# Kernel optimization log

Measured on AMD Instinct MI355X. Metric: run time of the kernel, lower is better.

## Reference

```python
"""One post-norm DeepNorm hybrid decoder layer (DEPTH=1).

Residual stream h (BATCH, SEQ, D_MODEL) is the normalised input of every mixer.
Token-mixing sub-layer (parallel branches, Griffin-style gated merge):
  proj = h @ w_in -> [pool channels | SSD z | SSD xBC | SSD dt | 2 gate logits]
  branch A: causal multi-scale average pooling minus identity (windows 2/4/8/16
            on four channel groups, cumulative-sum form), per-group linear map,
            per-channel scale                                  -> D_MODEL wide
  branch B: Mamba-2 SSD (depthwise causal conv on x/B/C, grouped B/C, chunked
            scan, SiLU-gated RMSNorm), projected 2*D_MODEL -> D_MODEL
  merged = sigmoid(g_A) * y_A + sigmoid(g_B) * y_B ; mix = merged @ w_out
  h <- LayerNorm(alpha * h + mix)
Channel mixer: h <- LayerNorm(alpha * h + relu(h @ w_up)^2 @ w_down)
Input x: (BATCH, SEQ, D_MODEL) float32.  Output: (BATCH, SEQ, D_MODEL).
"""
import jax, jax.numpy as jnp
from jax import lax
import numpy as np

D_MODEL = 1024
BATCH = 32
SEQ = 2048
DEPTH = 1

POOL_WIDTH = D_MODEL
POOL_WINDOWS = (2, 4, 8, 16)
POOL_GROUPS = len(POOL_WINDOWS)
POOL_GROUP_WIDTH = POOL_WIDTH // POOL_GROUPS
SSD_EXPAND = 2
SSD_INNER = SSD_EXPAND * D_MODEL
SSD_HEAD_DIM = 64
SSD_HEADS = SSD_INNER // SSD_HEAD_DIM
SSD_GROUPS = 8
SSD_HEADS_PER_GROUP = SSD_HEADS // SSD_GROUPS
SSD_STATE = 128
SSD_CONV = 4
SSD_CHUNK = 256
SSD_CONV_DIM = SSD_INNER + 2 * SSD_GROUPS * SSD_STATE
SSD_NORM_GROUP = SSD_INNER // SSD_GROUPS
D_FF = 4 * D_MODEL
N_BRANCHES = 2
OFF_POOL = POOL_WIDTH
OFF_Z = OFF_POOL + SSD_INNER
OFF_XBC = OFF_Z + SSD_CONV_DIM
OFF_DT = OFF_XBC + SSD_HEADS
IN_PROJ_WIDTH = OFF_DT + N_BRANCHES * D_MODEL
DEEPNORM_ALPHA = (2.0 * DEPTH) ** 0.25
DEEPNORM_BETA = (8.0 * DEPTH) ** -0.25
LN_EPS = 1e-5
RMS_EPS = 1e-5


def layer_norm(x, g, b):
    xf = x.astype(jnp.float32)
    mu = jnp.mean(xf, axis=-1, keepdims=True)
    var = jnp.mean(jnp.square(xf - mu), axis=-1, keepdims=True)
    return ((xf - mu) * lax.rsqrt(var + LN_EPS) * g + b).astype(x.dtype)


def causal_multiscale_pool(u):
    """u (B,S,POOL_WIDTH) -> trailing-window mean minus token, (B,S,G,Cg) f32."""
    bsz, s, _ = u.shape
    uf = u.astype(jnp.float32).reshape(bsz, s, POOL_GROUPS, POOL_GROUP_WIDTH)
    cs = jnp.cumsum(uf, axis=1)
    pos = jnp.arange(1, s + 1, dtype=jnp.float32)
    outs = []
    for gi, w in enumerate(POOL_WINDOWS):
        csg = cs[:, :, gi]
        lag = jnp.pad(csg, ((0, 0), (w, 0), (0, 0)))[:, :s]
        cnt = jnp.minimum(pos, float(w))[None, :, None]
        outs.append((csg - lag) / cnt)
    pooled = jnp.stack(outs, axis=2)
    return pooled - uf


def causal_depthwise_conv(u, w, b):
    """u (B,S,C), w (K,C), b (C,): y_t = sum_k w_k * u_{t-K+1+k} + b."""
    k_width = w.shape[0]
    s = u.shape[1]
    up = jnp.pad(u, ((0, 0), (k_width - 1, 0), (0, 0)))
    y = up[:, 0:s] * w[0]
    for k in range(1, k_width):
        y = y + up[:, k:k + s] * w[k]
    return y + b


def segsum_exp(a):
    """a (..., T) -> L (..., T, T), L[i,j] = exp(sum_{j<k<=i} a_k) for i>=j else 0."""
    t = a.shape[-1]
    cs = jnp.cumsum(a, axis=-1)
    seg = cs[..., :, None] - cs[..., None, :]
    mask = jnp.tril(jnp.ones((t, t), dtype=bool))
    return jnp.exp(jnp.where(mask, seg, -jnp.inf))


def ssd_chunked(xdt, da, bm, cm):
    """Mamba-2 SSD over chunks.
    xdt (B,S,G,R,P) = x*dt ; da (B,S,G,R) = A*dt ; bm, cm (B,S,G,N).
    Returns y (B,S,G,R,P) with h_t = exp(da_t) h_{t-1} + B_t xdt_t^T, y_t = h_t C_t.
    """
    bsz, s = xdt.shape[:2]
    n_chunks = -(-s // SSD_CHUNK)
    pad = n_chunks * SSD_CHUNK - s

    def to_chunks(t):
        t = jnp.pad(t, ((0, 0), (0, pad)) + ((0, 0),) * (t.ndim - 2))
        return t.reshape((bsz, n_chunks, SSD_CHUNK) + t.shape[2:])

    xc, ac, bc, cc = to_chunks(xdt), to_chunks(da), to_chunks(bm), to_chunks(cm)
    a_cs = jnp.cumsum(ac, axis=2)
    lmat = segsum_exp(jnp.moveaxis(ac, 2, -1))
    cb = jnp.einsum('bclgn,bcsgn->bcgls', cc, bc)
    y_diag = jnp.einsum('bcgls,bcgrls,bcsgrp->bclgrp', cb, lmat, xc)
    decay_to_end = jnp.exp(a_cs[:, :, -1:] - a_cs)
    states = jnp.einsum('bclgn,bclgr,bclgrp->bcgrpn', bc, decay_to_end, xc)
    chunk_decay = jnp.exp(a_cs[:, :, -1])

    def step(h, inp):
        s_c, d_c = inp
        return d_c[..., None, None] * h + s_c, h

    h0 = jnp.zeros_like(states[:, 0])
    _, prev = lax.scan(step, h0, (jnp.moveaxis(states, 1, 0), jnp.moveaxis(chunk_decay, 1, 0)))
    prev = jnp.moveaxis(prev, 0, 1)
    y_off = jnp.einsum('bclgn,bcgrpn,bclgr->bclgrp', cc, prev, jnp.exp(a_cs))
    y = (y_diag + y_off).reshape((bsz, n_chunks * SSD_CHUNK) + xdt.shape[2:])
    return y[:, :s]


def hybrid_layer(h, w_in, b_gates, conv_w, conv_b, dt_bias, a_log, d_skip,
                 ssd_norm_w, w_ssd_proj, w_pool_group, pool_scale, w_out,
                 ln1_g, ln1_b, w_up, w_down, ln2_g, ln2_b):
    bsz, s, _ = h.shape
    proj = h @ w_in
    u_pool, z, xbc, dt_raw, gate_logits = jnp.split(
        proj, [OFF_POOL, OFF_Z, OFF_XBC, OFF_DT], axis=-1)
    gates = jax.nn.sigmoid((gate_logits + b_gates).astype(jnp.float32))
    gates = gates.reshape(bsz, s, N_BRANCHES, D_MODEL)

    pooled = causal_multiscale_pool(u_pool)
    y_pool = jnp.einsum('bsgc,gcd->bsgd', pooled, w_pool_group)
    y_pool = y_pool.reshape(bsz, s, POOL_WIDTH) * pool_scale

    xbc = jax.nn.silu(causal_depthwise_conv(xbc, conv_w, conv_b))
    xs, bm, cm = jnp.split(xbc, [SSD_INNER, SSD_INNER + SSD_GROUPS * SSD_STATE], axis=-1)
    xs = xs.astype(jnp.float32).reshape(bsz, s, SSD_GROUPS, SSD_HEADS_PER_GROUP, SSD_HEAD_DIM)
    bm = bm.astype(jnp.float32).reshape(bsz, s, SSD_GROUPS, SSD_STATE)
    cm = cm.astype(jnp.float32).reshape(bsz, s, SSD_GROUPS, SSD_STATE)
    dt = jax.nn.softplus(dt_raw.astype(jnp.float32) + dt_bias)
    dt = dt.reshape(bsz, s, SSD_GROUPS, SSD_HEADS_PER_GROUP)
    a = -jnp.exp(a_log.astype(jnp.float32)).reshape(SSD_GROUPS, SSD_HEADS_PER_GROUP)
    d = d_skip.astype(jnp.float32).reshape(SSD_GROUPS, SSD_HEADS_PER_GROUP)
    y = ssd_chunked(xs * dt[..., None], dt * a, bm, cm) + d[..., None] * xs
    y = y.reshape(bsz, s, SSD_INNER)
    yg = (y * jax.nn.silu(z.astype(jnp.float32))).reshape(bsz, s, SSD_GROUPS, SSD_NORM_GROUP)
    yg = yg * lax.rsqrt(jnp.mean(jnp.square(yg), axis=-1, keepdims=True) + RMS_EPS)
    yg = yg.reshape(bsz, s, SSD_INNER) * ssd_norm_w
    y_ssd = yg.astype(h.dtype) @ w_ssd_proj

    merged = gates[:, :, 0] * y_pool + gates[:, :, 1] * y_ssd
    mix = merged.astype(h.dtype) @ w_out
    h = layer_norm(DEEPNORM_ALPHA * h + mix, ln1_g, ln1_b)

    ff = jnp.square(jax.nn.relu(h @ w_up)) @ w_down
    h = layer_norm(DEEPNORM_ALPHA * h + ff, ln2_g, ln2_b)
    return h


def setup_inputs(seed: int = 0) -> dict:
    key = jax.random.key(seed)
    ks = jax.random.split(key, 20)
    nrm = lambda k, shape: jax.random.normal(k, shape, dtype=jnp.float32)
    x = nrm(ks[0], (BATCH, SEQ, D_MODEL))
    w_in = nrm(ks[1], (DEPTH, D_MODEL, IN_PROJ_WIDTH)) * D_MODEL ** -0.5
    b_gates = 0.1 * nrm(ks[2], (DEPTH, N_BRANCHES * D_MODEL))
    conv_w = nrm(ks[3], (DEPTH, SSD_CONV, SSD_CONV_DIM)) * SSD_CONV ** -0.5
    conv_b = 0.02 * nrm(ks[4], (DEPTH, SSD_CONV_DIM))
    dt0 = jnp.exp(jax.random.uniform(ks[5], (DEPTH, SSD_HEADS), dtype=jnp.float32,
                                     minval=np.log(1e-3), maxval=np.log(1e-1)))
    dt_bias = dt0 + jnp.log(-jnp.expm1(-dt0))
    a_log = jnp.log(jax.random.uniform(ks[6], (DEPTH, SSD_HEADS), dtype=jnp.float32,
                                       minval=1.0, maxval=16.0))
    d_skip = 1.0 + 0.1 * nrm(ks[7], (DEPTH, SSD_HEADS))
    ssd_norm_w = 1.0 + 0.02 * nrm(ks[8], (DEPTH, SSD_INNER))
    w_ssd_proj = nrm(ks[9], (DEPTH, SSD_INNER, D_MODEL)) * SSD_INNER ** -0.5
    w_pool_group = nrm(ks[10], (DEPTH, POOL_GROUPS, POOL_GROUP_WIDTH, POOL_GROUP_WIDTH)) * POOL_GROUP_WIDTH ** -0.5
    pool_scale = 1.0 + 0.02 * nrm(ks[11], (DEPTH, POOL_WIDTH))
    w_out = nrm(ks[12], (DEPTH, D_MODEL, D_MODEL)) * (D_MODEL ** -0.5 * DEEPNORM_BETA)
    ln1_g = 1.0 + 0.02 * nrm(ks[13], (DEPTH, D_MODEL))
    ln1_b = 0.02 * nrm(ks[14], (DEPTH, D_MODEL))
    w_up = nrm(ks[15], (DEPTH, D_MODEL, D_FF)) * D_MODEL ** -0.5
    w_down = nrm(ks[16], (DEPTH, D_FF, D_MODEL)) * (D_FF ** -0.5 * DEEPNORM_BETA)
    ln2_g = 1.0 + 0.02 * nrm(ks[17], (DEPTH, D_MODEL))
    ln2_b = 0.02 * nrm(ks[18], (DEPTH, D_MODEL))
    return {"x": x, "w_in": w_in, "b_gates": b_gates, "conv_w": conv_w, "conv_b": conv_b,
            "dt_bias": dt_bias, "a_log": a_log, "d_skip": d_skip, "ssd_norm_w": ssd_norm_w,
            "w_ssd_proj": w_ssd_proj, "w_pool_group": w_pool_group, "pool_scale": pool_scale,
            "w_out": w_out, "ln1_g": ln1_g, "ln1_b": ln1_b, "w_up": w_up, "w_down": w_down,
            "ln2_g": ln2_g, "ln2_b": ln2_b}


def reference(x, w_in, b_gates, conv_w, conv_b, dt_bias, a_log, d_skip, ssd_norm_w,
              w_ssd_proj, w_pool_group, pool_scale, w_out, ln1_g, ln1_b, w_up, w_down,
              ln2_g, ln2_b):
    h = x
    for layer in range(DEPTH):
        h = hybrid_layer(h, w_in[layer], b_gates[layer], conv_w[layer], conv_b[layer],
                         dt_bias[layer], a_log[layer], d_skip[layer], ssd_norm_w[layer],
                         w_ssd_proj[layer], w_pool_group[layer], pool_scale[layer],
                         w_out[layer], ln1_g[layer], ln1_b[layer], w_up[layer],
                         w_down[layer], ln2_g[layer], ln2_b[layer])
    return h
```

## Files before the change

### kernel.hip

```cpp
#include <hip/hip_runtime.h>
#include <hip/hip_cooperative_groups.h>
#include <cstdio>
namespace cg = cooperative_groups;

#define LAS __attribute__((address_space(3)))
typedef unsigned short bf16_t;
typedef short bf16x8 __attribute__((ext_vector_type(8)));
typedef float f32x4 __attribute__((ext_vector_type(4)));
typedef float f32x2 __attribute__((ext_vector_type(2)));
typedef unsigned u32x4 __attribute__((ext_vector_type(4)));
typedef unsigned u32x2 __attribute__((ext_vector_type(2)));

constexpr int T_TOK = 65536, SEQ = 2048, DM = 1024, DFF = 4096;
constexpr int N1 = 6400;
constexpr int N2 = 3072;
constexpr float ALPHA = 1.189207115002721f;
constexpr float LN_EPS = 1e-5f, RMS_EPS = 1e-5f;
constexpr size_t MiB = 1024ull * 1024ull;
constexpr size_t WS_RA = 0;
constexpr size_t WS_RB = 512 * MiB;
constexpr size_t WS_RC = 768 * MiB;
constexpr size_t WS_DT = 896 * MiB;
constexpr size_t WS_W  = 904 * MiB;
constexpr size_t WS_WIN1 = WS_W;
constexpr size_t WS_WIN2 = WS_WIN1 + (size_t)N1 * 1024 * 2;
constexpr size_t WS_WP   = WS_WIN2 + (size_t)N2 * 1024 * 2;
constexpr size_t WS_WSSD = WS_WP + (size_t)1024 * 256 * 2;
constexpr size_t WS_WOUT = WS_WSSD + (size_t)1024 * 2048 * 2;
constexpr size_t WS_WUP  = WS_WOUT + (size_t)1024 * 1024 * 2;
constexpr size_t WS_WDN  = WS_WUP + (size_t)4096 * 1024 * 2;
constexpr size_t WS_END  = WS_WDN + (size_t)4096 * 1024 * 2;
constexpr int LDS_BYTES = 160000;
constexpr int NPHASE = 11;

struct Params { const float* in[19]; float* out; unsigned char* ws; int ph_lo, ph_hi; };

__device__ __forceinline__ unsigned cvt_pk_bf16(float lo, float hi) { unsigned r; asm volatile("v_cvt_pk_bf16_f32 %0, %1, %2" : "=v"(r) : "v"(lo), "v"(hi)); return r; }
__device__ __forceinline__ float bf_lo(unsigned u) { return __uint_as_float(u << 16); }
__device__ __forceinline__ float bf_hi(unsigned u) { return __uint_as_float(u & 0xffff0000u); }
__device__ __forceinline__ float bf2f(bf16_t b) { return __uint_as_float(((unsigned)b) << 16); }
__device__ __forceinline__ float sigmoidf_(float v) { return __builtin_amdgcn_rcpf(1.0f + __expf(-v)); }
__device__ __forceinline__ float siluf_(float v) { return v * __builtin_amdgcn_rcpf(1.0f + __expf(-v)); }
__device__ __forceinline__ float softplusf_(float v) { return fmaxf(v, 0.f) + log1pf(__expf(-fabsf(v))); }
__device__ __forceinline__ u32x4 pack8(f32x4 a, f32x4 b) { u32x4 w; w.x = cvt_pk_bf16(a[0], a[1]); w.y = cvt_pk_bf16(a[2], a[3]); w.z = cvt_pk_bf16(b[0], b[1]); w.w = cvt_pk_bf16(b[2], b[3]); return w; }
__device__ __forceinline__ void unpack8(u32x4 w, f32x4& a, f32x4& b) { a = (f32x4){bf_lo(w.x), bf_hi(w.x), bf_lo(w.y), bf_hi(w.y)}; b = (f32x4){bf_lo(w.z), bf_hi(w.z), bf_lo(w.w), bf_hi(w.w)}; }

namespace pg8 {
constexpr int BM = 256, BK = 64, HALF = 128, HTB = HALF * BK * 2, STAGE_BYTES = 8 * HTB, NXCD = 8, WGM = 8;
__device__ __forceinline__ int lds_byte(int r, int c) { const int st = (r >> 4) * 2 + (c >> 5), rr = r & 15, cc = c & 31, ob = rr * 64 + cc * 2; return st * 1024 + (ob ^ (((ob >> 9) & 1) << 5)); }
__device__ __forceinline__ void stage_rc(int b, int& R, int& C) { const int st = b / 1024, sb = b % 1024, swz = sb ^ (((sb >> 9) & 1) << 5); R = (st >> 1) * 16 + swz / 64; C = (st & 1) * 32 + (swz % 64) / 2; }
__device__ __forceinline__ int perm32(int rho) { const int n = rho >> 4, i = rho & 15; return 8 * (i >> 2) + 4 * n + (i & 3); }
struct Unit { int pm, pn; };
struct Gemm { const bf16_t* A; const bf16_t* Bt; int M, N, K, lda, ldb, a_pn_bytes; };
struct StaticOrder {
    int nM, nN, nwg, G, c, owner;
    __device__ void init(int M, int N, int G_, int c_, int owner_ = 0) { nM = M / BM; nN = N / BM; nwg = nM * nN; G = G_; c = c_; owner = owner_; }
    __device__ bool next(int i, Unit& u) const {
        if (owner) { const int pm = c + (i / nN) * G; if (pm >= nM) return false; u.pm = pm; u.pn = i % nN; return true; }
        const long L = (long)i * G + c; if (L >= nwg) return false;
        int wgid = (int)L; { const int q = nwg / NXCD, r = nwg % NXCD, xcd = wgid % NXCD, off = wgid / NXCD; wgid = (xcd < r ? xcd * (q + 1) : r * (q + 1) + (xcd - r) * q) + off; }
        const int nig = WGM * nN, gid = wgid / nig, fm = gid * WGM, gsz = (nM - fm) < WGM ? (nM - fm) : WGM;
        u.pm = fm + ((wgid % nig) % gsz); u.pn = (wgid % nig) / gsz; return true;
    }
};

template <int OFF> __device__ __forceinline__ void ds_rd128(bf16x8& dst, unsigned addr) { asm volatile("ds_read_b128 %0, %1 offset:%2" : "=v"(dst) : "v"(addr), "n"(OFF)); }
template <class Epi, bool NARROW = false>
__device__ __forceinline__ void gemm_phase(LAS unsigned char* lds, const Gemm g, const StaticOrder& S, const Epi& E) {
    int tid_l = threadIdx.x; asm volatile("" : "+v"(tid_l));
    const int tid = tid_l, wid = __builtin_amdgcn_readfirstlane(tid >> 6), lane = tid & 63, wr = wid >> 2, wc = wid & 3, fr = lane & 15, fq = lane >> 4;
    const int K = g.K, nt = K / BK;
    unsigned voffA[2], voffB[2];
#pragma unroll
    for (int i = 0; i < 2; ++i) { int R, C; stage_rc(tid * 16 + i * 8192, R, C); const int Rb = Epi::PERM ? ((R & ~31) + perm32(R & 31)) : R;
        voffA[i] = (unsigned)(R * g.lda + C) * 2u; voffB[i] = (unsigned)(Rb * g.ldb + C) * 2u; }
    const size_t kstep = (size_t)(BK * 2);
    const size_t hsA = (size_t)HALF * g.lda * 2, hsB = (size_t)HALF * g.ldb * 2;
// ... 216 lines not shown
#pragma unroll
        for (int ai = 0; ai < 2; ++ai)
#pragma unroll
            for (int m = 0; m < 4; ++m) { bf16_t* rowp = upb + (size_t)(row0 + ai * HALF + m * 16) * DFF + col0;
#pragma unroll
                for (int bj = 0; bj < 2; ++bj) { f32x4 v0 = acc[ai][bj][m][0], v1 = acc[ai][bj][m][1];
#pragma unroll
                    for (int j = 0; j < 4; ++j) { const float a = fmaxf(v0[j], 0.f), b = fmaxf(v1[j], 0.f); v0[j] = a * a; v1[j] = b * b; }
                    *(u32x4*)(rowp + bj * HALF) = pack8(v0, v1); } }
    }
};
struct EpiOut {
    static constexpr bool PERM = true;
    const float* x; bf16_t* v;
    __device__ __forceinline__ void operator()(AccRef acc, const Unit& u, int wr, int wc, int fr, int fq) const {
        const int row0 = u.pm * BM + wr * 64 + fr, col0 = u.pn * BM + wc * 32 + 8 * fq;
#pragma unroll
        for (int ai = 0; ai < 2; ++ai) {
            f32x4 xv[4][2][2];
#pragma unroll
            for (int m = 0; m < 4; ++m)
#pragma unroll
                for (int bj = 0; bj < 2; ++bj)
#pragma unroll
                    for (int n = 0; n < 2; ++n) xv[m][bj][n] = *(const f32x4*)(x + (size_t)(row0 + ai * HALF + m * 16) * DM + col0 + bj * HALF + n * 4);
#pragma unroll
            for (int m = 0; m < 4; ++m) { const size_t off = (size_t)(row0 + ai * HALF + m * 16) * DM + col0;
#pragma unroll
                for (int bj = 0; bj < 2; ++bj) *(u32x4*)(v + off + bj * HALF) = pack8(xv[m][bj][0] * ALPHA + acc[ai][bj][m][0], xv[m][bj][1] * ALPHA + acc[ai][bj][m][1]); }
            asm volatile("" ::: "memory");
        }
    }
};
struct EpiDown {
    static constexpr bool PERM = true;
    const bf16_t* h1b; bf16_t* y;
    __device__ __forceinline__ void operator()(AccRef acc, const Unit& u, int wr, int wc, int fr, int fq) const {
        const int row0 = u.pm * BM + wr * 64 + fr, col0 = u.pn * BM + wc * 32 + 8 * fq;
        u32x4 hw[2][4][2];
#pragma unroll
        for (int ai = 0; ai < 2; ++ai)
#pragma unroll
            for (int m = 0; m < 4; ++m)
#pragma unroll
                for (int bj = 0; bj < 2; ++bj) hw[ai][m][bj] = *(const u32x4*)(h1b + (size_t)(row0 + ai * HALF + m * 16) * DM + col0 + bj * HALF);
#pragma unroll
        for (int ai = 0; ai < 2; ++ai)
#pragma unroll
            for (int m = 0; m < 4; ++m) { const size_t off = (size_t)(row0 + ai * HALF + m * 16) * DM + col0;
#pragma unroll
                for (int bj = 0; bj < 2; ++bj) { f32x4 h0, h1; unpack8(hw[ai][m][bj], h0, h1);
                    *(u32x4*)(y + off + bj * HALF) = pack8(h0 * ALPHA + acc[ai][bj][m][0], h1 * ALPHA + acc[ai][bj][m][1]); } }
    }
};
}

struct TrJob { const float* src; int ld_src, col0, K, ncols, nvalid; bf16_t* dst; int ld_dst; const float* cscale; };
__device__ __forceinline__ int tr_tiles(int K, int ncols) { return (K / 64) * (ncols / 256); }
__device__ __forceinline__ bool tr_pick(const Params& p, int gt, TrJob& J, int& lt) {
    unsigned char* ws = p.ws; const float* w_in = p.in[1];
    bf16_t* win1 = (bf16_t*)(ws + WS_WIN1); bf16_t* win2 = (bf16_t*)(ws + WS_WIN2);
    int base = 0, n;
#define TRJ(SRC, LDS_, COL0, K_, NC, NV, DST, LDD, CS) do { n = tr_tiles((K_), (NC)); if (gt < base + n) { J.src = (SRC); J.ld_src = (LDS_); J.col0 = (COL0); J.K = (K_); J.ncols = (NC); J.nvalid = (NV); J.dst = (DST); J.ld_dst = (LDD); J.cscale = (CS); lt = gt - base; return true; } base += n; } while (0)
    TRJ(w_in, 9248, 3072, 1024, 4096, 4096, win1 + (size_t)2048 * 1024, 1024, nullptr);
    TRJ(p.in[15], 4096, 0, 1024, 4096, 4096, (bf16_t*)(ws + WS_WUP), 1024, nullptr);
    TRJ(p.in[16], 1024, 0, 4096, 1024, 1024, (bf16_t*)(ws + WS_WDN), 4096, nullptr);
    TRJ(w_in, 9248, 1024, 1024, 2048, 2048, win1, 1024, nullptr);
    TRJ(w_in, 9248, 7200, 1024, 2048, 2048, win2 + (size_t)1024 * 1024, 1024, nullptr);
    TRJ(p.in[9], 1024, 0, 2048, 1024, 1024, (bf16_t*)(ws + WS_WSSD), 2048, nullptr);
    TRJ(w_in, 9248, 0, 1024, 1024, 1024, win2, 1024, nullptr);
    TRJ(p.in[12], 1024, 0, 1024, 1024, 1024, (bf16_t*)(ws + WS_WOUT), 1024, nullptr);
    TRJ(w_in, 9248, 7168, 1024, 256, 32, win1 + (size_t)6144 * 1024, 1024, nullptr);
    TRJ(p.in[10], 256, 0, 256, 256, 256, (bf16_t*)(ws + WS_WP), 256, p.in[11]);
    TRJ(p.in[10] + 65536, 256, 0, 256, 256, 256, (bf16_t*)(ws + WS_WP) + 65536, 256, p.in[11] + 256);
    TRJ(p.in[10] + 2 * 65536, 256, 0, 256, 256, 256, (bf16_t*)(ws + WS_WP) + 2 * 65536, 256, p.in[11] + 512);
    TRJ(p.in[10] + 3 * 65536, 256, 0, 256, 256, 256, (bf16_t*)(ws + WS_WP) + 3 * 65536, 256, p.in[11] + 768);
#undef TRJ
    return false;
}
__device__ void phase0(const Params& p, unsigned char* smem) {
    unsigned char* ws = p.ws;
    { const float* __restrict__ x = p.in[0]; bf16_t* __restrict__ xb = (bf16_t*)(ws + WS_RC);
      const size_t nvec = (size_t)T_TOK * DM / 8, stride = (size_t)gridDim.x * blockDim.x;
      for (size_t i = (size_t)blockIdx.x * blockDim.x + threadIdx.x; i < nvec; i += 4 * stride) {
          f32x4 a[4], b[4];
#pragma unroll
          for (int k = 0; k < 4; ++k) { a[k] = *(const f32x4*)(x + (i + k * stride) * 8); b[k] = *(const f32x4*)(x + (i + k * stride) * 8 + 4); }
#pragma unroll
          for (int k = 0; k < 4; ++k) *(u32x4*)(xb + (i + k * stride) * 8) = pack8(a[k], b[k]); } }
    float* t = (float*)smem;
    const int tid = threadIdx.x;
    for (int gt = blockIdx.x; ; gt += gridDim.x) {
        TrJob J; int lt;
        if (!tr_pick(p, gt, J, lt)) break;
        const int tn = J.ncols / 256; const int k0 = (lt / tn) * 64, n0 = (lt % tn) * 256;
        __syncthreads();
        float v[4][8];
#pragma unroll
        for (int sb = 0; sb < 4; ++sb)
#pragma unroll
            for (int i = 0; i < 8; ++i) { const int k = (tid >> 6) + 8 * i, n = n0 + sb * 64 + (tid & 63); const int nc = n < J.nvalid ? n : 0;
                const float ld = J.src[(size_t)(k0 + k) * J.ld_src + J.col0 + nc]; v[sb][i] = n < J.nvalid ? ld : 0.f; }
#pragma unroll
        for (int sb = 0; sb < 4; ++sb) { const float sc = J.cscale ? J.cscale[n0 + sb * 64 + (tid & 63)] : 1.0f;
#pragma unroll
            for (int i = 0; i < 8; ++i) t[(sb * 64 + (tid >> 6) + 8 * i) * 65 + (tid & 63)] = v[sb][i] * sc; }
        __syncthreads();
        const int n = tid >> 3, kk = (tid & 7) * 8;
#pragma unroll
        for (int sb = 0; sb < 4; ++sb) { float e[8];
#pragma unroll
            for (int j = 0; j < 8; ++j) e[j] = t[(sb * 64 + kk + j) * 65 + n];
            u32x4 w; w.x = cvt_pk_bf16(e[0], e[1]); w.y = cvt_pk_bf16(e[2], e[3]); w.z = cvt_pk_bf16(e[4], e[5]); w.w = cvt_pk_bf16(e[6], e[7]);
            *(u32x4*)(J.dst + (size_t)(n0 + sb * 64 + n) * J.ld_dst + k0 + kk) = w; }
// ... 43 lines not shown
              ss += __shfl_xor(ss, 16); ss += __shfl_xor(ss, 8); ss += __shfl_xor(ss, 4); ss += __shfl_xor(ss, 2); ss += __shfl_xor(ss, 1);
              const float rstd = rsqrtf(ss * (1.0f / 256.0f) + RMS_EPS);
              const f32x4 w0 = *(const f32x4*)(norm_w + g * 256 + c0), w1 = *(const f32x4*)(norm_w + g * 256 + c0 + 4);
              u32x4 o; o.x = cvt_pk_bf16(e[0] * rstd * w0[0], e[1] * rstd * w0[1]); o.y = cvt_pk_bf16(e[2] * rstd * w0[2], e[3] * rstd * w0[3]);
              o.z = cvt_pk_bf16(e[4] * rstd * w1[0], e[5] * rstd * w1[1]); o.w = cvt_pk_bf16(e[6] * rstd * w1[2], e[7] * rstd * w1[3]);
              *(u32x4*)(zy + (t0 + tt) * 2048 + g * 256 + c0) = o; }
            __syncthreads();
        }
    }
}


constexpr int SX_STR = 144, SN_STR = 272, SZ_STR = 528;
constexpr int O_XT = 0;
constexpr int O_BT = O_XT + 256 * SX_STR;
constexpr int O_BN = O_BT + 128 * SX_STR;
constexpr int O_CN = O_BN + 64 * SN_STR;
constexpr int O_CB = O_CN + 64 * SN_STR;
constexpr int O_ZT = O_CB + 64 * SN_STR;
constexpr int O_ACS = O_ZT + 64 * SZ_STR;
constexpr int O_DT = O_ACS + 1024;
constexpr int O_WG = O_DT + 1024;
constexpr int O_EA = O_WG + 1024;
constexpr int O_SSQ = O_EA + 1024;
constexpr int O_RSTD = O_SSQ + 2048;
constexpr int O_CW = O_RSTD + 256;
constexpr int O_RSW = O_CW + 5 * 512 * 4;
constexpr int SSD_LDS = O_RSW + 2048;
static_assert(SSD_LDS <= LDS_BYTES, "LDS");
#define MFMA16(a, b, c) __builtin_amdgcn_mfma_f32_16x16x32_bf16((a), (b), (c), 0, 0, 0)

template <int CTRL> __device__ __forceinline__ float dpp_add(float v) { return v + __builtin_bit_cast(float, __builtin_amdgcn_update_dpp(0, __builtin_bit_cast(int, v), CTRL, 0xf, 0xf, false)); }
__device__ __forceinline__ float row16_sum(float v) { v = dpp_add<0xB1>(v); v = dpp_add<0x4E>(v); v = dpp_add<0x124>(v); v = dpp_add<0x128>(v); return v; }
__device__ __forceinline__ f32x4 unpack4(u32x2 w) { return (f32x4){bf_lo(w.x), bf_hi(w.x), bf_lo(w.y), bf_hi(w.y)}; }

__device__ void phase_ssd(const Params& p, LAS unsigned char* sm) {
    unsigned char* ws = p.ws;
    const bf16_t* xbc = (const bf16_t*)(ws + WS_RA); bf16_t* zy = (bf16_t*)(ws + WS_RB); const float* dtb = (const float*)(ws + WS_DT);
    const float* conv_w = p.in[3]; const float* conv_b = p.in[4]; const float* a_log = p.in[6]; const float* d_skip = p.in[7]; const float* norm_w = p.in[8];
    const int tid = threadIdx.x, lane = tid & 63, w = __builtin_amdgcn_readfirstlane(tid >> 6), c = lane & 15, q = lane >> 4;
    const int r = w >> 1, ph = w & 1;
    const int tq = tid >> 7, ch0 = (tid & 127) * 4;
    LAS float* ACS = (LAS float*)(sm + O_ACS); LAS float* DTV = (LAS float*)(sm + O_DT); LAS float* WG = (LAS float*)(sm + O_WG); LAS float* EA = (LAS float*)(sm + O_EA);
    LAS float* SSQ = (LAS float*)(sm + O_SSQ); LAS float* RSTD = (LAS float*)(sm + O_RSTD);
    for (int item = blockIdx.x; item < 256; item += gridDim.x) {
        const int b = item >> 3, g = item & 7;
#define SSD_GCOL(CH) ((CH) < 256 ? g * 256 + (CH) : ((CH) < 384 ? 1792 + g * 128 + (CH) : 2688 + g * 128 + (CH)))
        { const int gcol = SSD_GCOL(ch0);
        __syncthreads();
        if (tq == 0) {
#pragma unroll
            for (int k = 0; k < 4; ++k) *(LAS f32x4*)(sm + O_CW + (k * 512 + ch0) * 4) = *(const f32x4*)(conv_w + k * 4096 + gcol);
            *(LAS f32x4*)(sm + O_CW + (4 * 512 + ch0) * 4) = *(const f32x4*)(conv_b + gcol); }
        __syncthreads(); }
        const float d_r = d_skip[g * 4 + r];
        const float a_w = -__expf(a_log[g * 4 + (w & 3)]);
        const int prow0 = r * 64 + ph * 32 + c;
        const float nw0 = norm_w[g * 256 + prow0], nw1 = norm_w[g * 256 + prow0 + 16];
        f32x4 accH[8][2];
#pragma unroll
        for (int nt = 0; nt < 8; ++nt)
#pragma unroll
            for (int pt = 0; pt < 2; ++pt) accH[nt][pt] = (f32x4){0.f, 0.f, 0.f, 0.f};
        u32x2 raw[19]; u32x4 zr[4]; float dtn = 0.f;
#define SSD_ISSUE(SUBN) do { int sn_ = (SUBN); asm volatile("" : "+s"(sn_)); int tid_ = tid; asm volatile("" : "+v"(tid_)); const int ch_ = (tid_ & 127) * 4; const int gc_ = SSD_GCOL(ch_); \
            const int sl0_ = sn_ * 64 + (tid_ >> 7) * 16 - 3; const bf16_t* rp_ = xbc + ((size_t)b * SEQ + (sl0_ < 0 ? 0 : sl0_)) * 4096 + gc_; \
            _Pragma("unroll") for (int i = 0; i < 19; ++i) { const int sl = sl0_ + i; \
// ... 216 lines not shown
    int tl = threadIdx.x; asm volatile("" : "+v"(tl));
    const int lane = tl & 63, wv = tl >> 6;
    f32x4 gv[4], bv[4];
#pragma unroll
    for (int i = 0; i < 2; ++i) { gv[2 * i] = *(const f32x4*)(gam + lane * 8 + 512 * i); gv[2 * i + 1] = *(const f32x4*)(gam + lane * 8 + 512 * i + 4);
        bv[2 * i] = *(const f32x4*)(bet + lane * 8 + 512 * i); bv[2 * i + 1] = *(const f32x4*)(bet + lane * 8 + 512 * i + 4); }
#pragma unroll 1
    for (int k = 0; k < 8; ++k) { const int row0 = r0 + wv * 32 + k * 4;
        u32x4 rw[4][2];
#pragma unroll
        for (int rr = 0; rr < 4; ++rr)
#pragma unroll
            for (int i = 0; i < 2; ++i) rw[rr][i] = *(const u32x4*)(src + (size_t)(row0 + rr) * DM + lane * 8 + 512 * i);
#pragma unroll
        for (int rr = 0; rr < 4; ++rr) {
            f32x4 v[4]; unpack8(rw[rr][0], v[0], v[1]); unpack8(rw[rr][1], v[2], v[3]);
            float sm = 0.f;
#pragma unroll
            for (int i = 0; i < 4; ++i) sm += (v[i][0] + v[i][1]) + (v[i][2] + v[i][3]);
#pragma unroll
            for (int o = 32; o >= 1; o >>= 1) sm += __shfl_xor(sm, o);
            const float mu = sm * (1.0f / 1024.0f); float q = 0.f;
#pragma unroll
            for (int i = 0; i < 4; ++i) { v[i] -= mu; q += (v[i][0] * v[i][0] + v[i][1] * v[i][1]) + (v[i][2] * v[i][2] + v[i][3] * v[i][3]); }
#pragma unroll
            for (int o = 32; o >= 1; o >>= 1) q += __shfl_xor(q, o);
            const float rstd = rsqrtf(q * (1.0f / 1024.0f) + LN_EPS);
#pragma unroll
            for (int i = 0; i < 2; ++i) *(u32x4*)(dst + (size_t)(row0 + rr) * DM + lane * 8 + 512 * i) = pack8(v[2 * i] * rstd * gv[2 * i] + bv[2 * i], v[2 * i + 1] * rstd * gv[2 * i + 1] + bv[2 * i + 1]);
        }
    }
}

__global__ void __launch_bounds__(512, 2) mega(Params p) {
    extern __shared__ __attribute__((aligned(16))) unsigned char lds_raw[];
    LAS unsigned char* lds = (LAS unsigned char*)lds_raw;
    cg::grid_group grid = cg::this_grid();
    unsigned char* ws = p.ws;
    const int G = gridDim.x, c = blockIdx.x;
#ifndef PHMASK
#define PHMASK 0x7ff
#endif
#define IN(k) (((PHMASK >> (k)) & 1) && p.ph_lo <= (k) && (k) < p.ph_hi)
#define SEAM(k) do { if (IN(k) && IN((k) + 1)) grid.sync(); } while (0)
    if (IN(0)) phase0(p, lds_raw);
    SEAM(0);
    if (IN(1)) {
        { pg8::Gemm g{(const bf16_t*)(ws + WS_RC), (const bf16_t*)(ws + WS_WIN1), T_TOK, N1 - 256, 1024, 1024, 1024, 0};
          pg8::StaticOrder S; S.init(T_TOK, N1 - 256, G, c);
          pg8::EpiG1 E{(bf16_t*)(ws + WS_RB), (bf16_t*)(ws + WS_RA), (float*)(ws + WS_DT), p.in[5], 0};
          pg8::gemm_phase<pg8::EpiG1>(lds, g, S, E); }
        { pg8::Gemm g{(const bf16_t*)(ws + WS_RC), (const bf16_t*)(ws + WS_WIN1) + (size_t)(N1 - 256) * 1024, T_TOK, 256, 1024, 1024, 1024, 0};
          pg8::StaticOrder S; S.init(T_TOK, 256, G, c);
          pg8::EpiG1 E{(bf16_t*)(ws + WS_RB), (bf16_t*)(ws + WS_RA), (float*)(ws + WS_DT), p.in[5], 24};
          pg8::gemm_phase<pg8::EpiG1, true>(lds, g, S, E); }
    }
    SEAM(1);
    #ifdef SSD_SIMPLE
    if (IN(2)) phase_ssd_simple(p, lds_raw);
#else
    if (IN(2)) phase_ssd(p, lds);
#endif
    SEAM(2);
    if (IN(3)) {
        pg8::Gemm g{(const bf16_t*)(ws + WS_RC), (const bf16_t*)(ws + WS_WIN2), T_TOK, N2, 1024, 1024, 1024, 0};
        pg8::StaticOrder S; S.init(T_TOK, N2, G, c);
        pg8::EpiG2 E{(bf16_t*)(ws + WS_RA), (bf16_t*)(ws + WS_RA + 128 * MiB), p.in[2]};
        pg8::gemm_phase<pg8::EpiG2>(lds, g, S, E);
    }
    SEAM(3);
    if (IN(5)) {
        bf16_t* merged = (bf16_t*)(ws + WS_RC); const bf16_t* gates = (const bf16_t*)(ws + WS_RA + 128 * MiB);
        pg8::StaticOrder S; S.init(T_TOK, 1024, G, c);
        const pg8::Gemm gp{(const bf16_t*)(ws + WS_RA + 384 * MiB), (const bf16_t*)(ws + WS_WP), T_TOK, 1024, 256, 1024, 256, 512};
        const pg8::Gemm gs{(const bf16_t*)(ws + WS_RB), (const bf16_t*)(ws + WS_WSSD), T_TOK, 1024, 2048, 2048, 2048, 0};
        if ((c & 1) == 0) {
            { pg8::Unit u; for (int i = 0; S.next(i, u); ++i) pool_tile(p, u.pm, u.pn); }
            __syncthreads();
            { pg8::EpiPool<true> E{merged, gates}; pg8::gemm_phase<pg8::EpiPool<true>>(lds, gp, S, E); }
            { pg8::EpiSsd<false> E{merged, gates}; pg8::gemm_phase<pg8::EpiSsd<false>>(lds, gs, S, E); }
        } else {
            { pg8::EpiSsd<true> E{merged, gates}; pg8::gemm_phase<pg8::EpiSsd<true>>(lds, gs, S, E); }
            { pg8::Unit u; for (int i = 0; S.next(i, u); ++i) pool_tile(p, u.pm, u.pn); }
            __syncthreads();
            { pg8::EpiPool<false> E{merged, gates}; pg8::gemm_phase<pg8::EpiPool<false>>(lds, gp, S, E); }
        }
    }
    SEAM(5);
    if (IN(6)) {
        pg8::Gemm g{(const bf16_t*)(ws + WS_RC), (const bf16_t*)(ws + WS_WOUT), T_TOK, 1024, 1024, 1024, 1024, 0};
        pg8::StaticOrder S; S.init(T_TOK, 1024, G, c, 1);
        pg8::EpiOut E{p.in[0], (bf16_t*)(ws + WS_RB)};
        pg8::gemm_phase<pg8::EpiOut>(lds, g, S, E);
        __syncthreads();
        for (int pm = c; pm < T_TOK / 256; pm += G) ln_panel_bf16((const bf16_t*)(ws + WS_RB), (bf16_t*)(ws + WS_RC), p.in[13], p.in[14], pm * 256);
    }
    SEAM(6);
    if (IN(8)) {
        pg8::Gemm g{(const bf16_t*)(ws + WS_RC), (const bf16_t*)(ws + WS_WUP), T_TOK, DFF, 1024, 1024, 1024, 0};
        pg8::StaticOrder S; S.init(T_TOK, DFF, G, c);
        pg8::EpiUp E{(bf16_t*)(ws + WS_RA)};
        pg8::gemm_phase<pg8::EpiUp>(lds, g, S, E);
    }
    SEAM(8);
    if (IN(9)) {
        pg8::Gemm g{(const bf16_t*)(ws + WS_RA), (const bf16_t*)(ws + WS_WDN), T_TOK, 1024, DFF, DFF, DFF, 0};
        pg8::StaticOrder S; S.init(T_TOK, 1024, G, c);
        pg8::EpiDown E{(const bf16_t*)(ws + WS_RC), (bf16_t*)(ws + WS_RB)};
        pg8::gemm_phase<pg8::EpiDown>(lds, g, S, E);
    }
    SEAM(9);
    if (IN(10)) phase_ln<false>((const bf16_t*)(ws + WS_RB), (void*)p.out, p.in[17], p.in[18]);
#undef IN
#undef SEAM
}

#ifndef DUPMASK
#define DUPMASK 0
#endif
#ifndef ONE_LAUNCH
#define ONE_LAUNCH 1
#endif
extern "C" void kernel_launch(void* const* d_in, const int* in_sizes, int n_in, void* d_out, int out_size, void* d_ws, size_t ws_size, hipStream_t stream) {
    static int grid = 0;
    if (grid == 0) {
        if (n_in != 19 || ws_size < WS_END) { fprintf(stderr, "kernel_launch: need 19 inputs and >= %zu bytes of workspace; got %d, %zu\n", (size_t)WS_END, n_in, ws_size); grid = -1; return; }
        int dev = 0, cus = 0, per_cu = 0;
        hipGetDevice(&dev); hipDeviceGetAttribute(&cus, hipDeviceAttributeMultiprocessorCount, dev);
        if (hipFuncSetAttribute((const void*)mega, hipFuncAttributeMaxDynamicSharedMemorySize, LDS_BYTES) != hipSuccess) { fprintf(stderr, "kernel_launch: hipFuncSetAttribute failed\n"); grid = -1; return; }
        if (hipOccupancyMaxActiveBlocksPerMultiprocessor(&per_cu, (const void*)mega, 512, LDS_BYTES) != hipSuccess || per_cu < 1) { fprintf(stderr, "kernel_launch: occupancy query says %d\n", per_cu); per_cu = 1; }
        (void)hipGetLastError();
        grid = cus;
    }
    if (grid < 0) return;
    Params p{};
    for (int i = 0; i < 19; ++i) p.in[i] = (const float*)d_in[i];
    p.out = (float*)d_out; p.ws = (unsigned char*)d_ws;
#if ONE_LAUNCH
    p.ph_lo = 0; p.ph_hi = NPHASE;
    void* args[] = {&p};
    hipError_t e = hipLaunchCooperativeKernel((const void*)mega, dim3(grid), dim3(512), args, LDS_BYTES, stream);
    if (e != hipSuccess) fprintf(stderr, "cooperative launch failed: %s (grid %d)\n", hipGetErrorString(e), grid);
#else
    for (int ph = 0; ph < NPHASE; ++ph) { p.ph_lo = ph; p.ph_hi = ph + 1;
        for (int rep = 0; rep < (((DUPMASK >> ph) & 1) ? 2 : 1); ++rep) hipLaunchKernelGGL(mega, dim3(grid), dim3(512), LDS_BYTES, stream, p); }
#endif
}
```

Baseline: 3.486 ms.

## Fuse final LayerNorm into down-projection GEMM epilogue via cross-block row statistics

Removes the separate final LayerNorm phase and its grid-wide seam. The down-projection epilogue now computes per-row partial sums and sums of squares over its 256-column tile. It publishes them to a global buffer with an atomic counter per row panel, spins until all 4 column tiles have arrived, then normalises and writes fp32 output directly. This saves the bf16 round-trip of the residual and one grid barrier. In exchange it adds inter-block spin-waits that depend on all column tiles of a panel being co-resident or scheduled in order, plus a single-pass variance formula.

```diff
diff --git a/kernel.hip b/kernel.hip
--- a/kernel.hip
+++ b/kernel.hip
@@ -30,6 +30,9 @@
 constexpr size_t WS_WUP  = WS_WOUT + (size_t)1024 * 1024 * 2;
 constexpr size_t WS_WDN  = WS_WUP + (size_t)4096 * 1024 * 2;
 constexpr size_t WS_END  = WS_WDN + (size_t)4096 * 1024 * 2;
+constexpr size_t WS_X2   = WS_END;
+constexpr size_t WS_CNT2 = WS_X2 + (size_t)T_TOK * 4 * 8;
+constexpr size_t WS_END2 = WS_CNT2 + 256 * 256;
 constexpr int LDS_BYTES = 160000;
 constexpr int NPHASE = 11;
 
@@ -43,6 +46,7 @@
 __device__ __forceinline__ float siluf_(float v) { return v * __builtin_amdgcn_rcpf(1.0f + __expf(-v)); }
 __device__ __forceinline__ float softplusf_(float v) { return fmaxf(v, 0.f) + log1pf(__expf(-fabsf(v))); }
 __device__ __forceinline__ u32x4 pack8(f32x4 a, f32x4 b) { u32x4 w; w.x = cvt_pk_bf16(a[0], a[1]); w.y = cvt_pk_bf16(a[2], a[3]); w.z = cvt_pk_bf16(b[0], b[1]); w.w = cvt_pk_bf16(b[2], b[3]); return w; }
+__device__ __forceinline__ f32x4 unpack4(u32x2 w) { return (f32x4){bf_lo(w.x), bf_hi(w.x), bf_lo(w.y), bf_hi(w.y)}; }
 __device__ __forceinline__ void unpack8(u32x4 w, f32x4& a, f32x4& b) { a = (f32x4){bf_lo(w.x), bf_hi(w.x), bf_lo(w.y), bf_hi(w.y)}; b = (f32x4){bf_lo(w.z), bf_hi(w.z), bf_lo(w.w), bf_hi(w.w)}; }
 
 namespace pg8 {
@@ -325,25 +329,62 @@
         }
     }
 };
-struct EpiDown {
-    static constexpr bool PERM = true;
-    const bf16_t* h1b; bf16_t* y;
-    __device__ __forceinline__ void operator()(AccRef acc, const Unit& u, int wr, int wc, int fr, int fq) const {
-        const int row0 = u.pm * BM + wr * 64 + fr, col0 = u.pn * BM + wc * 32 + 8 * fq;
-        u32x4 hw[2][4][2];
+struct EpiDownLN {
+    static constexpr bool PERM = false;
+    const bf16_t* h1b; float* out; unsigned long long* xs; unsigned* cnt; const float* g2; const float* b2; LAS unsigned char* tab;
+    __device__ __forceinline__ void operator()(f32x4 (&acc)[2][2][4][2], const Unit& u, int wr, int wc, int fr, int fq) const {
+        const int row0 = u.pm * BM + wr * 64 + fr, col0 = u.pn * BM + wc * 32 + 4 * fq;
+        LAS f32x2* P = (LAS f32x2*)tab;
+        LAS f32x2* S = (LAS f32x2*)(tab + 8192);
+#pragma unroll
+        for (int ai = 0; ai < 2; ++ai) {
+            u32x2 hw[4][2][2];
+#pragma unroll
+            for (int m = 0; m < 4; ++m)
+#pragma unroll
+                for (int bj = 0; bj < 2; ++bj)
+#pragma unroll
+                    for (int n = 0; n < 2; ++n) hw[m][bj][n] = *(const u32x2*)(h1b + (size_t)(row0 + ai * HALF + m * 16) * DM + col0 + bj * HALF + n * 16);
+#pragma unroll
+            for (int m = 0; m < 4; ++m) { float s1 = 0.f, s2 = 0.f;
+#pragma unroll
+                for (int bj = 0; bj < 2; ++bj)
+#pragma unroll
+                    for (int n = 0; n < 2; ++n) { const f32x4 v = unpack4(hw[m][bj][n]) * ALPHA + acc[ai][bj][m][n]; acc[ai][bj][m][n] = v;
+                        s1 += (v[0] + v[1]) + (v[2] + v[3]); s2 += (v[0] * v[0] + v[1] * v[1]) + (v[2] * v[2] + v[3] * v[3]); }
+                s1 += __shfl_xor(s1, 16); s2 += __shfl_xor(s2, 16); s1 += __shfl_xor(s1, 32); s2 += __shfl_xor(s2, 32);
+                if (fq == 0) P[(ai * HALF + wr * 64 + m * 16 + fr) * 4 + wc] = (f32x2){s1, s2}; }
+            asm volatile("" ::: "memory");
+        }
+        asm volatile("s_waitcnt lgkmcnt(0)" ::: "memory"); __builtin_amdgcn_s_barrier(); __builtin_amdgcn_s_barrier(); asm volatile("" ::: "memory");
+        const int tid = threadIdx.x;
+        if (tid < 256) { const f32x2 a = P[tid * 4 + 0], b = P[tid * 4 + 1], c = P[tid * 4 + 2], d = P[tid * 4 + 3];
+            const float t1 = (a.x + b.x) + (c.x + d.x), t2 = (a.y + b.y) + (c.y + d.y);
+            __hip_atomic_store(xs + ((size_t)(u.pm * BM + tid) * 4 + u.pn), ((unsigned long long)__float_as_uint(t2) << 32) | __float_as_uint(t1), __ATOMIC_RELAXED, __HIP_MEMORY_SCOPE_AGENT);
+            asm volatile("s_waitcnt vmcnt(0)" ::: "memory");
+            if ((tid & 63) == 0) __hip_atomic_fetch_add(cnt + 64 * u.pm, 1u, __ATOMIC_RELEASE, __HIP_MEMORY_SCOPE_AGENT); }
+        if (tid < 64) { while ((unsigned)__builtin_amdgcn_readfirstlane(__hip_atomic_load(cnt + 64 * u.pm, __ATOMIC_RELAXED, __HIP_MEMORY_SCOPE_AGENT)) < 16u) __builtin_amdgcn_s_sleep(2);
+            __builtin_amdgcn_fence(__ATOMIC_ACQUIRE, "agent"); asm volatile("s_waitcnt vmcnt(0)" ::: "memory"); }
+        asm volatile("s_waitcnt vmcnt(0) lgkmcnt(0)" ::: "memory"); __builtin_amdgcn_s_barrier(); __builtin_amdgcn_s_barrier(); asm volatile("" ::: "memory");
+        if (tid < 256) { float t1 = 0.f, t2 = 0.f;
+#pragma unroll
+            for (int t = 0; t < 4; ++t) { const unsigned long long w = __hip_atomic_load(xs + ((size_t)(u.pm * BM + tid) * 4 + t), __ATOMIC_RELAXED, __HIP_MEMORY_SCOPE_AGENT); t1 += __uint_as_float((unsigned)w); t2 += __uint_as_float((unsigned)(w >> 32)); }
+            const float mu = t1 * (1.0f / 1024.0f); S[tid] = (f32x2){mu, rsqrtf(fmaxf(t2 * (1.0f / 1024.0f) - mu * mu, 0.f) + LN_EPS)}; }
+        asm volatile("s_waitcnt vmcnt(0) lgkmcnt(0)" ::: "memory"); __builtin_amdgcn_s_barrier(); __builtin_amdgcn_s_barrier(); asm volatile("" ::: "memory");
+        f32x4 gv[2][2], bv[2][2];
+#pragma unroll
+        for (int bj = 0; bj < 2; ++bj)
+#pragma unroll
+            for (int n = 0; n < 2; ++n) { gv[bj][n] = *(const f32x4*)(g2 + col0 + bj * HALF + n * 16); bv[bj][n] = *(const f32x4*)(b2 + col0 + bj * HALF + n * 16); }
 #pragma unroll
         for (int ai = 0; ai < 2; ++ai)
 #pragma unroll
-            for (int m = 0; m < 4; ++m)
-#pragma unroll
-                for (int bj = 0; bj < 2; ++bj) hw[ai][m][bj] = *(const u32x4*)(h1b + (size_t)(row0 + ai * HALF + m * 16) * DM + col0 + bj * HALF);
-#pragma unroll
-        for (int ai = 0; ai < 2; ++ai)
-#pragma unroll
-            for (int m = 0; m < 4; ++m) { const size_t off = (size_t)(row0 + ai * HALF + m * 16) * DM + col0;
-#pragma unroll
-                for (int bj = 0; bj < 2; ++bj) { f32x4 h0, h1; unpack8(hw[ai][m][bj], h0, h1);
-                    *(u32x4*)(y + off + bj * HALF) = pack8(h0 * ALPHA + acc[ai][bj][m][0], h1 * ALPHA + acc[ai][bj][m][1]); } }
+            for (int m = 0; m < 4; ++m) { const int r = ai * HALF + wr * 64 + m * 16 + fr; const f32x2 sr = S[r]; const size_t off = (size_t)(u.pm * BM + r) * DM + col0;
+#pragma unroll
+                for (int bj = 0; bj < 2; ++bj)
+#pragma unroll
+                    for (int n = 0; n < 2; ++n) *(f32x4*)(out + off + bj * HALF + n * 16) = (acc[ai][bj][m][n] - sr.x) * sr.y * gv[bj][n] + bv[bj][n]; }
+        asm volatile("s_waitcnt lgkmcnt(0)" ::: "memory"); __builtin_amdgcn_s_barrier(); __builtin_amdgcn_s_barrier(); asm volatile("" ::: "memory");
     }
 };
 }
@@ -373,6 +414,7 @@
 }
 __device__ void phase0(const Params& p, unsigned char* smem) {
     unsigned char* ws = p.ws;
+    { unsigned* cz = (unsigned*)(ws + WS_CNT2); const int gt_ = blockIdx.x * blockDim.x + threadIdx.x; if (gt_ < 256 * 64) cz[gt_] = 0u; }
     { const float* __restrict__ x = p.in[0]; bf16_t* __restrict__ xb = (bf16_t*)(ws + WS_RC);
       const size_t nvec = (size_t)T_TOK * DM / 8, stride = (size_t)gridDim.x * blockDim.x;
       for (size_t i = (size_t)blockIdx.x * blockDim.x + threadIdx.x; i < nvec; i += 4 * stride) {
@@ -482,7 +524,6 @@
 
 template <int CTRL> __device__ __forceinline__ float dpp_add(float v) { return v + __builtin_bit_cast(float, __builtin_amdgcn_update_dpp(0, __builtin_bit_cast(int, v), CTRL, 0xf, 0xf, false)); }
 __device__ __forceinline__ float row16_sum(float v) { v = dpp_add<0xB1>(v); v = dpp_add<0x4E>(v); v = dpp_add<0x124>(v); v = dpp_add<0x128>(v); return v; }
-__device__ __forceinline__ f32x4 unpack4(u32x2 w) { return (f32x4){bf_lo(w.x), bf_hi(w.x), bf_lo(w.y), bf_hi(w.y)}; }
 
 __device__ void phase_ssd(const Params& p, LAS unsigned char* sm) {
     unsigned char* ws = p.ws;
@@ -839,11 +880,9 @@
     if (IN(9)) {
         pg8::Gemm g{(const bf16_t*)(ws + WS_RA), (const bf16_t*)(ws + WS_WDN), T_TOK, 1024, DFF, DFF, DFF, 0};
         pg8::StaticOrder S; S.init(T_TOK, 1024, G, c);
-        pg8::EpiDown E{(const bf16_t*)(ws + WS_RC), (bf16_t*)(ws + WS_RB)};
-        pg8::gemm_phase<pg8::EpiDown>(lds, g, S, E);
-    }
-    SEAM(9);
-    if (IN(10)) phase_ln<false>((const bf16_t*)(ws + WS_RB), (void*)p.out, p.in[17], p.in[18]);
+        pg8::EpiDownLN E{(const bf16_t*)(ws + WS_RC), p.out, (unsigned long long*)(ws + WS_X2), (unsigned*)(ws + WS_CNT2), p.in[17], p.in[18], lds + 131072};
+        pg8::gemm_phase<pg8::EpiDownLN>(lds, g, S, E);
+    }
 #undef IN
 #undef SEAM
 }
@@ -857,7 +896,7 @@
 extern "C" void kernel_launch(void* const* d_in, const int* in_sizes, int n_in, void* d_out, int out_size, void* d_ws, size_t ws_size, hipStream_t stream) {
     static int grid = 0;
     if (grid == 0) {
-        if (n_in != 19 || ws_size < WS_END) { fprintf(stderr, "kernel_launch: need 19 inputs and >= %zu bytes of workspace; got %d, %zu\n", (size_t)WS_END, n_in, ws_size); grid = -1; return; }
+        if (n_in != 19 || ws_size < WS_END2) { fprintf(stderr, "kernel_launch: need 19 inputs and >= %zu bytes of workspace; got %d, %zu\n", (size_t)WS_END, n_in, ws_size); grid = -1; return; }
         int dev = 0, cus = 0, per_cu = 0;
         hipGetDevice(&dev); hipDeviceGetAttribute(&cus, hipDeviceAttributeMultiprocessorCount, dev);
         if (hipFuncSetAttribute((const void*)mega, hipFuncAttributeMaxDynamicSharedMemorySize, LDS_BYTES) != hipSuccess) { fprintf(stderr, "kernel_launch: hipFuncSetAttribute failed\n"); grid = -1; return; }
```

Result: no change. 3.457 ms (-0.8%).

## Replace cooperative grid.sync with hierarchical per-XCD atomic barrier between phases

Applied to the files above, without the earlier changes.

Replaces grid.sync at every phase seam after the first with a custom two-level barrier. Blocks first arrive on a per-XCD counter, then one leader per XCD arrives on a top-level counter, and each XCD releases its own blocks through a generation word. The aim is to cut the cost of a grid-wide sync across the 10 seams by keeping most atomic traffic inside each XCD. In exchange it adds a workspace region for barrier words, a small LDS slot, spin-timeout escape logic, and depends on reading the XCC id register. A wrong count or hardware id would cause a deadlock or silent desync.

```diff
diff --git a/kernel.hip b/kernel.hip
--- a/kernel.hip
+++ b/kernel.hip
@@ -30,7 +30,9 @@
 constexpr size_t WS_WUP  = WS_WOUT + (size_t)1024 * 1024 * 2;
 constexpr size_t WS_WDN  = WS_WUP + (size_t)4096 * 1024 * 2;
 constexpr size_t WS_END  = WS_WDN + (size_t)4096 * 1024 * 2;
-constexpr int LDS_BYTES = 160000;
+constexpr size_t WS_BAR = WS_END;
+constexpr int LDS_BYTES = 160016;
+constexpr int LDS_XB = 160000;
 constexpr int NPHASE = 11;
 
 struct Params { const float* in[19]; float* out; unsigned char* ws; int ph_lo, ph_hi; };
@@ -765,18 +767,85 @@
     }
 }
 
+#define XB_TMO      128
+#define XB_XCNT(j)  (256  + 64 * (j))
+#define XB_XSUB(j)  (1280 + 64 * (j))
+#define XB_XGEN(j)  (2304 + 64 * (j))
+#define XB_TOP      3328
+#define XB_TOPGEN   3392
+#define XCD_BAR_WORDS 3456
+#define XB_SPIN_CAP (1u << 18)
+__device__ __forceinline__ unsigned xb_ld(unsigned* p)              { return __hip_atomic_load(p, __ATOMIC_RELAXED, __HIP_MEMORY_SCOPE_AGENT); }
+__device__ __forceinline__ unsigned xb_add(unsigned* p, unsigned v) { return __hip_atomic_fetch_add(p, v, __ATOMIC_RELAXED, __HIP_MEMORY_SCOPE_AGENT); }
+__device__ __forceinline__ unsigned xb_xcc_id() { return (unsigned)__builtin_amdgcn_s_getreg((3 << 11) | 20) & 0xFu; }
+#define XB_SPIN(cond, bar) do { unsigned _sp = 0; while (cond) { __builtin_amdgcn_s_sleep(1); \
+    if ((++_sp & 255u) == 0u) { if (xb_ld(&(bar)[XB_TMO])) break; if (_sp > XB_SPIN_CAP) { atomicAdd(&(bar)[XB_TMO], 1u); break; } } } } while (0)
+struct XcdBarrier { unsigned* bar; unsigned x; volatile LAS unsigned* st; };
+__device__ __forceinline__ XcdBarrier xcd_barrier_post(unsigned* bar, volatile LAS unsigned* st) {
+    XcdBarrier b; b.bar = bar; b.x = xb_xcc_id(); b.st = st;
+    if (threadIdx.x == 0) (void)xb_add(&bar[XB_XCNT(b.x)], 1u);
+    return b;
+}
+__device__ __forceinline__ void xcd_barrier_complete(unsigned* bar, unsigned x, unsigned& nloc, unsigned& nx) {
+    const unsigned G = gridDim.x * gridDim.y * gridDim.z;
+    unsigned sum, cnt, mine, sp = 0u;
+    for (;;) {
+        sum = 0u; cnt = 0u; mine = 0u;
+#pragma unroll
+        for (unsigned j = 0; j < 16; ++j) { const unsigned c = xb_ld(&bar[XB_XCNT(j)]); sum += c; cnt += (c > 0u) ? 1u : 0u; mine = (j == x) ? c : mine; }
+        if (sum == G) break;
+        __builtin_amdgcn_s_sleep(1);
+        if ((++sp & 255u) == 0u) { if (xb_ld(&bar[XB_TMO])) break; if (sp > XB_SPIN_CAP) { atomicAdd(&bar[XB_TMO], 1u); break; } }
+    }
+    nloc = mine > 0u ? mine : 1u; nx = cnt > 0u ? cnt : 1u;
+}
+__device__ __forceinline__ void xcd_barrier(const XcdBarrier& b) {
+    asm volatile("s_waitcnt vmcnt(0)" ::: "memory");
+    __syncthreads();
+    if (threadIdx.x == 0) {
+        unsigned* bar = b.bar;
+        __builtin_amdgcn_s_waitcnt(0);
+        unsigned nloc = b.st[0], nx = b.st[1];
+        if (nloc == 0u) { xcd_barrier_complete(bar, b.x, nloc, nx); b.st[0] = nloc; b.st[1] = nx; }
+        const unsigned old = xb_add(&bar[XB_XSUB(b.x)], 1u);
+        const unsigned gen = old / nloc;
+        if (old + 1u == (gen + 1u) * nloc) {
+            __builtin_amdgcn_fence(__ATOMIC_RELEASE, "agent");
+            asm volatile("s_waitcnt vmcnt(0)" ::: "memory");
+            const unsigned og = xb_add(&bar[XB_TOP], 1u);
+            const unsigned tg = og / nx;
+            if (og + 1u == (tg + 1u) * nx) xb_add(&bar[XB_TOPGEN], 1u);
+            else XB_SPIN(xb_ld(&bar[XB_TOPGEN]) == tg, bar);
+            __builtin_amdgcn_fence(__ATOMIC_ACQUIRE, "agent");
+            xb_add(&bar[XB_XGEN(b.x)], 1u);
+            asm volatile("s_waitcnt vmcnt(0)" ::: "memory");
+        } else {
+            XB_SPIN(xb_ld(&bar[XB_XGEN(b.x)]) == gen, bar);
+            __builtin_amdgcn_fence(__ATOMIC_ACQUIRE, "agent");
+            asm volatile("s_waitcnt vmcnt(0)" ::: "memory");
+        }
+    }
+    __syncthreads();
+}
+
 __global__ void __launch_bounds__(512, 2) mega(Params p) {
     extern __shared__ __attribute__((aligned(16))) unsigned char lds_raw[];
     LAS unsigned char* lds = (LAS unsigned char*)lds_raw;
     cg::grid_group grid = cg::this_grid();
     unsigned char* ws = p.ws;
     const int G = gridDim.x, c = blockIdx.x;
+    volatile LAS unsigned* xb_st = (volatile LAS unsigned*)(lds + LDS_XB);
+    unsigned* xb_words = (unsigned*)(ws + WS_BAR);
+    if (threadIdx.x == 0) { xb_st[0] = 0u; xb_st[1] = 0u; }
+    __syncthreads();
+    XcdBarrier xb; xb.bar = xb_words; xb.x = 0u; xb.st = xb_st;
 #ifndef PHMASK
 #define PHMASK 0x7ff
 #endif
 #define IN(k) (((PHMASK >> (k)) & 1) && p.ph_lo <= (k) && (k) < p.ph_hi)
-#define SEAM(k) do { if (IN(k) && IN((k) + 1)) grid.sync(); } while (0)
-    if (IN(0)) phase0(p, lds_raw);
+#define SEAM(k) do { if (IN(k) && IN((k) + 1)) { if ((k) == 0) { grid.sync(); xb = xcd_barrier_post(xb_words, xb_st); } else xcd_barrier(xb); } } while (0)
+    if (IN(0)) { if (c == 0) for (int i = threadIdx.x; i < XCD_BAR_WORDS; i += blockDim.x) xb_words[i] = 0u;
+        phase0(p, lds_raw); }
     SEAM(0);
     if (IN(1)) {
         { pg8::Gemm g{(const bf16_t*)(ws + WS_RC), (const bf16_t*)(ws + WS_WIN1), T_TOK, N1 - 256, 1024, 1024, 1024, 0};
@@ -857,7 +926,7 @@
 extern "C" void kernel_launch(void* const* d_in, const int* in_sizes, int n_in, void* d_out, int out_size, void* d_ws, size_t ws_size, hipStream_t stream) {
     static int grid = 0;
     if (grid == 0) {
-        if (n_in != 19 || ws_size < WS_END) { fprintf(stderr, "kernel_launch: need 19 inputs and >= %zu bytes of workspace; got %d, %zu\n", (size_t)WS_END, n_in, ws_size); grid = -1; return; }
+        if (n_in != 19 || ws_size < WS_END + 16384) { fprintf(stderr, "kernel_launch: need 19 inputs and >= %zu bytes of workspace; got %d, %zu\n", (size_t)WS_END, n_in, ws_size); grid = -1; return; }
         int dev = 0, cus = 0, per_cu = 0;
         hipGetDevice(&dev); hipDeviceGetAttribute(&cus, hipDeviceAttributeMultiprocessorCount, dev);
         if (hipFuncSetAttribute((const void*)mega, hipFuncAttributeMaxDynamicSharedMemorySize, LDS_BYTES) != hipSuccess) { fprintf(stderr, "kernel_launch: hipFuncSetAttribute failed\n"); grid = -1; return; }
```

Result: faster. 3.364 ms (-3.5%).
